# Performance work log

Measured on AMD Instinct MI355X. Metric: run time of the kernel, lower is better.

## Reference

```python
"""Four-layer conditioned hybrid decoder trunk.

Even layers: one combined input projection whose columns are split between a
Griffin recurrent block (width-4 causal depthwise conv + RG-LRU, GeLU gate
branch) and an xLSTM mLSTM matrix-memory block (chunkwise-parallel,
exponential input gate, sigmoid forget gate, running-max stabiliser). The two
head-group outputs are concatenated and mapped back by one output projection.
Odd layers: stick-breaking attention (no softmax, no positional encoding,
strictly causal), swept in 128-query blocks over the causal key prefix.
Every token mixer is followed by a SwiGLU FFN. Every sub-layer is pre-RMSNorm
with adaLN shift/scale/gate from the per-sequence conditioning vector c.

Inputs:  x (BATCH, SEQ, D_MODEL) float32, c (BATCH, D_MODEL) float32, weights.
Output:  (BATCH, SEQ, D_MODEL).
"""
import jax, jax.numpy as jnp
from jax import lax
import numpy as np

D_MODEL = 2048
BATCH = 2
SEQ = 4096
DEPTH = 4

MIX_WIDTH = D_MODEL
EPS = 1e-6
LRU_WIDTH = MIX_WIDTH // 2
LRU_BLOCKS = 8
LRU_BLOCK_W = LRU_WIDTH // LRU_BLOCKS
CONV_W = 4
LRU_C = 8.0
MLSTM_WIDTH = MIX_WIDTH // 2
MLSTM_HEADS = 4
MLSTM_DV = MLSTM_WIDTH // MLSTM_HEADS
MLSTM_DK = MLSTM_DV // 2
MLSTM_QK = MLSTM_HEADS * MLSTM_DK
MLSTM_CHUNK = 128
AB_IN = 2 * LRU_WIDTH + 2 * MLSTM_QK + 2 * MLSTM_WIDTH + 2 * MLSTM_HEADS
SB_HEADS = 16
SB_HEAD_DIM = MIX_WIDTH // SB_HEADS
SB_BLOCK = 128
FFN_HIDDEN = ((8 * D_MODEL // 3 + 255) // 256) * 256


def rmsnorm(x, g):
    xf = x.astype(jnp.float32)
    y = xf * lax.rsqrt(jnp.mean(xf * xf, axis=-1, keepdims=True) + EPS)
    return (y * g.astype(jnp.float32)).astype(x.dtype)


def causal_depthwise_conv(x, w, b):
    C = x.shape[-1]
    y = lax.conv_general_dilated(x, w[:, None, :], window_strides=(1,), padding=[(CONV_W - 1, 0)],
                                 dimension_numbers=("NWC", "WIO", "NWC"), feature_group_count=C)
    return y + b


def _linear_recurrence_combine(e1, e2):
    a1, b1 = e1
    a2, b2 = e2
    return a1 * a2, a2 * b1 + b2


def rglru(x, gate_w, gate_b, lam):
    B, S, _ = x.shape
    xb = x.reshape(B, S, LRU_BLOCKS, LRU_BLOCK_W)
    g = jnp.einsum("bsnd,gnde->gbsne", xb, gate_w).reshape(2, B, S, LRU_WIDTH) + gate_b[:, None, None, :]
    r = jax.nn.sigmoid(g[0])
    i = jax.nn.sigmoid(g[1])
    log_a = LRU_C * r * jax.nn.log_sigmoid(lam)
    a = jnp.exp(log_a)
    u = jnp.sqrt(-jnp.expm1(2.0 * log_a)) * (i * x)
    _, h = lax.associative_scan(_linear_recurrence_combine, (a, u), axis=1)
    return h


def mlstm_chunkwise(q, k, v, ig, fg):
    B, S, H, _ = q.shape
    L = MLSTM_CHUNK
    NC = S // L

    def chunks(t):
        t = t.reshape((B, NC, L, H) + t.shape[3:])
        return jnp.moveaxis(jnp.moveaxis(t, 1, 0), 3, 2)

    qc = chunks(q)
    kc = chunks(k * (MLSTM_DK ** -0.5))
    vc = chunks(v)
    lic = chunks(ig)
    lfc = chunks(jax.nn.log_sigmoid(fg))
    causal = jnp.tril(jnp.ones((L, L), dtype=bool))

    def step(carry, xs):
        C, n, m = carry
        qb, kb, vb, li, lf = xs
        bcum = jnp.cumsum(lf, axis=-1)
        Dm = jnp.where(causal, bcum[..., :, None] - bcum[..., None, :] + li[..., None, :], -jnp.inf)
        m_inter = bcum + m[..., None]
        m_t = jnp.maximum(m_inter, jnp.max(Dm, axis=-1))
        w_intra = jnp.exp(Dm - m_t[..., None])
        w_inter = jnp.exp(m_inter - m_t)
        s = jnp.einsum("bhtd,bhsd->bhts", qb, kb) * w_intra
        num = jnp.einsum("bhts,bhsv->bhtv", s, vb) + w_inter[..., None] * jnp.einsum("bhvd,bhtd->bhtv", C, qb)
        den = jnp.sum(s, axis=-1) + w_inter * jnp.einsum("bhd,bhtd->bht", n, qb)
        h = num / jnp.maximum(jnp.abs(den), jnp.exp(-m_t))[..., None]
        b_last = bcum[..., -1]
        gk = b_last[..., None] - bcum + li
        m_new = jnp.maximum(b_last + m, jnp.max(gk, axis=-1))
        decay = jnp.exp(b_last + m - m_new)
        wk = jnp.exp(gk - m_new[..., None])
        C_new = decay[..., None, None] * C + jnp.einsum("bhs,bhsv,bhsd->bhvd", wk, vb, kb)
        n_new = decay[..., None] * n + jnp.einsum("bhs,bhsd->bhd", wk, kb)
        return (C_new, n_new, m_new), h

    init = (jnp.zeros((B, H, MLSTM_DV, MLSTM_DK), jnp.float32),
            jnp.zeros((B, H, MLSTM_DK), jnp.float32),
            jnp.zeros((B, H), jnp.float32))
    _, hs = lax.scan(step, init, (qc, kc, vc, lic, lfc))
    return jnp.transpose(hs, (1, 0, 3, 2, 4)).reshape(B, S, H, MLSTM_DV)


def rglru_mlstm_mixer(h, w_in, w_out, conv_w, conv_b, gate_w, gate_b, lam, m_gate_b, m_norm_g):
    B, S, _ = h.shape
    f32 = jnp.float32
    proj = (h @ w_in).astype(f32)
    cuts = np.cumsum([LRU_WIDTH, LRU_WIDTH, MLSTM_QK, MLSTM_QK, MLSTM_WIDTH, MLSTM_WIDTH, MLSTM_HEADS])
    xa, ya, q, k, v, o, ig, fg = jnp.split(proj, cuts, axis=-1)
    xa = causal_depthwise_conv(xa, conv_w.astype(f32), conv_b.astype(f32))
    out_a = rglru(xa, gate_w.astype(f32), gate_b.astype(f32), lam.astype(f32)) * jax.nn.gelu(ya)
    mgb = m_gate_b.astype(f32)
    hb = mlstm_chunkwise(q.reshape(B, S, MLSTM_HEADS, MLSTM_DK), k.reshape(B, S, MLSTM_HEADS, MLSTM_DK),
                         v.reshape(B, S, MLSTM_HEADS, MLSTM_DV), ig + mgb[0], fg + mgb[1])
    hb = hb * lax.rsqrt(jnp.mean(hb * hb, axis=-1, keepdims=True) + EPS)
    hb = hb * m_norm_g.astype(f32).reshape(MLSTM_HEADS, MLSTM_DV)
    out_b = hb.reshape(B, S, MLSTM_WIDTH) * jax.nn.sigmoid(o)
    mix = jnp.concatenate([out_a, out_b], axis=-1).astype(h.dtype)
    return mix @ w_out


def _stick_breaking_block(qb, kp, vp, start):
    z = jnp.einsum("bhtd,bhsd->bhts", qb, kp) * (SB_HEAD_DIM ** -0.5)
    t_idx = start + jnp.arange(qb.shape[2])
    s_idx = jnp.arange(kp.shape[2])
    mask = s_idx[None, :] < t_idx[:, None]
    log_omb = jnp.where(mask, -jax.nn.softplus(z), 0.0)
    rev = lax.cumsum(log_omb, axis=3, reverse=True)
    log_A = jax.nn.log_sigmoid(z) + (rev - log_omb)
    A = jnp.where(mask, jnp.exp(log_A), 0.0)
    return jnp.einsum("bhts,bhsd->bhtd", A, vp)


def stick_breaking_mixer(h, w_qkv, w_out):
    B, S, _ = h.shape
    qkv = (h @ w_qkv).astype(jnp.float32).reshape(B, S, 3, SB_HEADS, SB_HEAD_DIM)
    qkv = jnp.transpose(qkv, (2, 0, 3, 1, 4))
    q, k, v = qkv[0], qkv[1], qkv[2]
    outs = []
    for start in range(0, S, SB_BLOCK):
        end = start + SB_BLOCK
        outs.append(_stick_breaking_block(q[:, :, start:end], k[:, :, :end], v[:, :, :end], start))
    o = jnp.concatenate(outs, axis=2)
    o = jnp.transpose(o, (0, 2, 1, 3)).reshape(B, S, SB_HEADS * SB_HEAD_DIM).astype(h.dtype)
    return o @ w_out


def swiglu(h, w1, w3, w2):
    return (jax.nn.silu(h @ w1) * (h @ w3)) @ w2


def setup_inputs(seed: int = 0) -> dict:
    key = jax.random.key(seed)
    ks = jax.random.split(key, 24)
    f32 = jnp.float32
    ne, no = (DEPTH + 1) // 2, DEPTH // 2

    def nrm(k, shape, scale):
        return jax.random.normal(k, shape, f32) * scale

    u = jax.random.uniform(ks[13], (ne, LRU_WIDTH), f32, 0.9, 0.999)
    mlstm_gate_b = jnp.stack([nrm(ks[14], (ne, MLSTM_HEADS), 0.1),
                              jax.random.uniform(ks[15], (ne, MLSTM_HEADS), f32, 3.0, 6.0)], axis=1)
    return {
        "x": nrm(ks[0], (BATCH, SEQ, D_MODEL), 1.0),
        "c": nrm(ks[1], (BATCH, D_MODEL), 1.0),
        "ada_w": nrm(ks[2], (DEPTH, 2, D_MODEL, 3 * D_MODEL), 0.5 * D_MODEL ** -0.5),
        "ada_b": nrm(ks[3], (DEPTH, 2, 3 * D_MODEL), 0.02),
        "norm_g": 1.0 + nrm(ks[4], (DEPTH, 2, D_MODEL), 0.02),
        "final_g": 1.0 + nrm(ks[5], (D_MODEL,), 0.02),
        "ffn_w1": nrm(ks[6], (DEPTH, D_MODEL, FFN_HIDDEN), D_MODEL ** -0.5),
        "ffn_w3": nrm(ks[7], (DEPTH, D_MODEL, FFN_HIDDEN), D_MODEL ** -0.5),
        "ffn_w2": nrm(ks[8], (DEPTH, FFN_HIDDEN, D_MODEL), FFN_HIDDEN ** -0.5),
        "ab_w_in": nrm(ks[9], (ne, D_MODEL, AB_IN), D_MODEL ** -0.5),
        "ab_w_out": nrm(ks[10], (ne, MIX_WIDTH, D_MODEL), MIX_WIDTH ** -0.5),
        "lru_conv_w": nrm(ks[11], (ne, CONV_W, LRU_WIDTH), CONV_W ** -0.5),
        "lru_conv_b": nrm(ks[12], (ne, LRU_WIDTH), 0.02),
        "lru_gate_w": nrm(ks[16], (ne, 2, LRU_BLOCKS, LRU_BLOCK_W, LRU_BLOCK_W), LRU_BLOCK_W ** -0.5),
        "lru_gate_b": nrm(ks[17], (ne, 2, LRU_WIDTH), 0.02),
        "lru_lambda": jnp.log(u) - jnp.log1p(-u),
        "mlstm_gate_b": mlstm_gate_b,
        "mlstm_norm_g": 1.0 + nrm(ks[18], (ne, MLSTM_WIDTH), 0.02),
        "sb_w_qkv": nrm(ks[19], (no, D_MODEL, 3 * SB_HEADS * SB_HEAD_DIM), D_MODEL ** -0.5),
        "sb_w_out": nrm(ks[20], (no, SB_HEADS * SB_HEAD_DIM, D_MODEL), (SB_HEADS * SB_HEAD_DIM) ** -0.5),
    }


def reference(x, c, ada_w, ada_b, norm_g, final_g, ffn_w1, ffn_w3, ffn_w2,
              ab_w_in, ab_w_out, lru_conv_w, lru_conv_b, lru_gate_w, lru_gate_b, lru_lambda,
              mlstm_gate_b, mlstm_norm_g, sb_w_qkv, sb_w_out):
    c_act = jax.nn.silu(c)
    for layer in range(DEPTH):
        j = layer // 2
        shift, scale, gate = jnp.split(c_act @ ada_w[layer, 0] + ada_b[layer, 0], 3, axis=-1)
        hn = rmsnorm(x, norm_g[layer, 0]) * (1.0 + scale[:, None, :]) + shift[:, None, :]
        if layer % 2 == 0:
            y = rglru_mlstm_mixer(hn, ab_w_in[j], ab_w_out[j], lru_conv_w[j], lru_conv_b[j],
                                  lru_gate_w[j], lru_gate_b[j], lru_lambda[j],
                                  mlstm_gate_b[j], mlstm_norm_g[j])
        else:
            y = stick_breaking_mixer(hn, sb_w_qkv[j], sb_w_out[j])
        x = x + gate[:, None, :] * y
        shift, scale, gate = jnp.split(c_act @ ada_w[layer, 1] + ada_b[layer, 1], 3, axis=-1)
        hn = rmsnorm(x, norm_g[layer, 1]) * (1.0 + scale[:, None, :]) + shift[:, None, :]
        x = x + gate[:, None, :] * swiglu(hn, ffn_w1[layer], ffn_w3[layer], ffn_w2[layer])
    return rmsnorm(x, final_g)
```

## Files before the change

### kernel.hip

```cpp
#include <hip/hip_runtime.h>
#include <cstdio>
#include <cstdint>

constexpr int NWAVES = 8;
constexpr int BATCH = 2, SEQ = 4096, DM = 2048, DEPTH = 4, M = BATCH * SEQ;
constexpr int LRU_W = 1024, NBLK = 8, BW = 128;
constexpr int MLW = 1024, MH = 4, DV = 256, DK = 128, MQK = 512, CH = 128, NCH = SEQ / CH;
constexpr int AB_IN = 5128, AB_IN_PAD = 5376;
constexpr int SBH = 16, SBD = 128;
constexpr int FF = 5632;
constexpr float EPS = 1e-6f;
constexpr float LOG2E = 1.4426950408889634f, LN2 = 0.6931471805599453f;

constexpr size_t MiB = 1u << 20;
constexpr size_t WS_CTL = 0, CTL_ZERO_BYTES = 1 * MiB;
constexpr size_t WS_MOD = 1 * MiB;
constexpr size_t WS_WABIN = 2 * MiB;
constexpr size_t WS_WABOUT = 44 * MiB;
constexpr size_t WS_WQKV = 60 * MiB;
constexpr size_t WS_WSBO = 108 * MiB;
constexpr size_t WS_W13 = 124 * MiB;
constexpr size_t WS_W2 = 300 * MiB;
constexpr size_t WS_HN = 388 * MiB;
constexpr size_t WS_P0 = 420 * MiB;
constexpr size_t WS_IG = 516 * MiB;
constexpr size_t WS_MIX = 517 * MiB;
constexpr size_t WS_ACT = 549 * MiB;
constexpr size_t WS_DC = 637 * MiB;
constexpr size_t WS_CIN = 669 * MiB;
constexpr size_t WS_SMALL = 685 * MiB;
constexpr size_t WS_HLOC = 686 * MiB;
constexpr size_t WS_PCUM = 718 * MiB;
// ... 343 lines not shown
            if (og + 1u == (tg + 1u) * nx) xb_add(&bar[XB_TOPGEN], 1u);
            else XB_SPIN(xb_ld(&bar[XB_TOPGEN]) == tg, bar);
            __builtin_amdgcn_fence(__ATOMIC_ACQUIRE, "agent");
            xb_add(&bar[XB_XGEN(b.x)], 1u);
            asm volatile("s_waitcnt vmcnt(0)" ::: "memory");
        } else {
            XB_SPIN(xb_ld(&bar[XB_XGEN(b.x)]) == gen, bar);
            __builtin_amdgcn_fence(__ATOMIC_ACQUIRE, "agent");
            asm volatile("s_waitcnt vmcnt(0)" ::: "memory");
        }
    }
    __syncthreads();
}


struct Args { const float* in[20]; float* out; unsigned char* ws; };
typedef const __attribute__((address_space(4))) Args* KArgs;

__device__ __forceinline__ void transpose_item(const float* W, int K, int N, bf16* WT, int mode, LAS float* scr, int item, int lane) {
    const int nblk = (N + 31) / 32, kb = item / nblk, nb = item % nblk, k0 = 64 * kb, n0 = 32 * nb;
    const int nn = n0 + (lane & 31); const bool ok = nn < N;
#pragma unroll 8
    for (int i = 0; i < 32; ++i) { const int kk = 2 * i + (lane >> 5); scr[kk * 33 + (lane & 31)] = ok ? W[(size_t)(k0 + kk) * N + nn] : 0.f; }
    LDS_WAIT(); asm volatile("" ::: "memory");
    const int c = lane & 7;
    int r0 = n0; if (mode) r0 = 256 * (n0 >> 7) + (n0 & 127) + (mode == 2 ? 128 : 0);
#pragma unroll
    for (int j = 0; j < 4; ++j) { const int n = (lane >> 3) + 8 * j; const LAS float* s = scr + (8 * c) * 33 + n;
        v4u o; o.x = pk2(s[0 * 33], s[1 * 33]); o.y = pk2(s[2 * 33], s[3 * 33]); o.z = pk2(s[4 * 33], s[5 * 33]); o.w = pk2(s[6 * 33], s[7 * 33]);
        if (n0 + n < N) *(GAS v4u*)(WT + (size_t)(r0 + n) * K + k0 + 8 * c) = o; }
    LDS_WAIT(); asm volatile("" ::: "memory");
}

__device__ __forceinline__ void p0_prologue(KArgs args, LAS unsigned char* lds, int tid, int lane, int wave, int vcu, int G) {
    unsigned char* ws = args->ws;
    const int bx = blockIdx.x;
    if (bx < 192) {
        LAS float* cs = (LAS float*)lds;
        LAS float* red = (LAS float*)(lds + 16384);
        const float* c = args->in[1];
        for (int i = tid; i < 4096; i += 512) { const float v = c[i]; cs[i] = v / (1.f + __expf(-v)); }
        __syncthreads();
        const int mat = bx / 24, cg = bx % 24;
        const float* Wp = args->in[2] + (size_t)mat * 2048 * 6144 + cg * 256 + lane * 4;
        f32x4 a0 = {0.f, 0.f, 0.f, 0.f}, a1 = {0.f, 0.f, 0.f, 0.f};
        const int kbeg = wave * 256;
#pragma unroll 8
        for (int k = kbeg; k < kbeg + 256; ++k) { const f32x4 w = *(const GAS f32x4*)(Wp + (size_t)k * 6144); const float c0 = cs[k], c1 = cs[2048 + k]; a0 += c0 * w; a1 += c1 * w; }
        *(LAS f32x4*)(red + (wave * 2 + 0) * 256 + lane * 4) = a0; *(LAS f32x4*)(red + (wave * 2 + 1) * 256 + lane * 4) = a1;
        __syncthreads();
        { const int b = tid >> 8, col = tid & 255; float s = args->in[3][mat * 6144 + cg * 256 + col];
#pragma unroll
          for (int w = 0; w < 8; ++w) s += red[(w * 2 + b) * 256 + col];
          ((float*)(ws + WS_MOD))[(mat * 2 + b) * 6144 + cg * 256 + col] = s; }
        __syncthreads();
    }
    LAS float* scr = (LAS float*)(lds + wave * 16384);
    const int gw = vcu * NWAVES + wave, NGW = G * NWAVES;
    constexpr int I_ABIN = 32 * 161, I_SQ = 32 * 64, I_QKV = 32 * 192, I_W1 = 32 * 176, I_W2 = 88 * 64;
    constexpr int NITEMS = 2 * (I_ABIN + 2 * I_SQ + I_QKV) + 4 * (2 * I_W1 + I_W2) + 256;
    for (int it = gw; it < NITEMS; it += NGW) {
        int r = it;
        if (r < 2 * I_ABIN) { const int j = r / I_ABIN; transpose_item(args->in[9] + (size_t)j * 2048 * AB_IN, 2048, AB_IN, (bf16*)(ws + WS_WABIN) + (size_t)j * AB_IN_PAD * 2048, 0, scr, r % I_ABIN, lane); continue; } r -= 2 * I_ABIN;
        if (r < 2 * I_SQ) { const int j = r / I_SQ; transpose_item(args->in[10] + (size_t)j * 2048 * 2048, 2048, 2048, (bf16*)(ws + WS_WABOUT) + (size_t)j * 2048 * 2048, 0, scr, r % I_SQ, lane); continue; } r -= 2 * I_SQ;
        if (r < 2 * I_QKV) { const int j = r / I_QKV; transpose_item(args->in[18] + (size_t)j * 2048 * 6144, 2048, 6144, (bf16*)(ws + WS_WQKV) + (size_t)j * 6144 * 2048, 0, scr, r % I_QKV, lane); continue; } r -= 2 * I_QKV;
        if (r < 2 * I_SQ) { const int j = r / I_SQ; transpose_item(args->in[19] + (size_t)j * 2048 * 2048, 2048, 2048, (bf16*)(ws + WS_WSBO) + (size_t)j * 2048 * 2048, 0, scr, r % I_SQ, lane); continue; } r -= 2 * I_SQ;
// ... 90 lines not shown
    LAS float* KS = (LAS float*)(lds + 65536);
    LAS float* sm = (LAS float*)(lds + SM_OFF); LAS float *s_li = sm, *s_lf = sm + 128, *s_bc = sm + 256, *s_g = sm + 384, *s_sc = sm + 768;
    const size_t rowbase = (size_t)b * SEQ + c * CH; const int uidx = (b * MH + h) * NCH + c;
    if (tid < 128) { s_li[tid] = P.IG[(rowbase + tid) * 4 + h] + P.mgb[h]; s_lf[tid] = logsigmoidf_(P.FG[(rowbase + tid) * 4 + h] + P.mgb[MH + h]); }
    __syncthreads();
    if (tid == 0) { float acc = 0.f, G = -INFINITY; for (int s = 0; s < 128; ++s) { acc += s_lf[s]; s_bc[s] = acc; const float g = s_li[s] - acc; s_g[s] = g; G = fmaxf(G, g); } s_sc[0] = G; s_sc[1] = acc; }
    __syncthreads();
    { const float G = s_sc[0]; const int s = tid >> 2, q = tid & 3; const float w = __expf(s_g[s] - G);
      const bf16* vp = P.Vm + (rowbase + s) * MLW + h * DV;
#pragma unroll
      for (int i = 0; i < 8; ++i) { const int ch = q + 4 * i; *(LAS v4u*)(VS + s * 256 + ch * 8) = *(const GAS v4u*)(vp + ch * 8); }
      const bf16* kp = P.Km + (rowbase + s) * MQK + h * DK + q * 32;
#pragma unroll
      for (int i = 0; i < 4; ++i) { const v4u kk = *(const GAS v4u*)(kp + i * 8); LAS float* d = KS + s * 128 + q * 32 + i * 8;
          d[0] = w * bflo(kk.x); d[1] = w * bfhi(kk.x); d[2] = w * bflo(kk.y); d[3] = w * bfhi(kk.y); d[4] = w * bflo(kk.z); d[5] = w * bfhi(kk.z); d[6] = w * bflo(kk.w); d[7] = w * bfhi(kk.w); } }
    __syncthreads();
    { const int d = tid & 127, vg = tid >> 7;
      float* dc = P.DC + ((size_t)uidx * DV + vg * 64) * DK + d;
#pragma unroll 1
      for (int i = 0; i < 64; ++i) { const LAS bf16* vcol = VS + vg * 64 + i; float acc = 0.f;
#pragma unroll 8
          for (int s = 0; s < 128; ++s) acc += KS[s * 128 + d] * bf2f(vcol[s * 256]);
          dc[(size_t)i * DK] = acc; }
      if (tid < 128) { float a = 0.f; for (int s = 0; s < 128; ++s) a += KS[s * 128 + tid]; P.DN[uidx * DK + tid] = a; }
      if (tid == 0) { P.MLOC[uidx] = s_sc[1] + s_sc[0]; P.BLAST[uidx] = s_sc[1]; } }
    __syncthreads();
}

__device__ __forceinline__ void mx2_mlstm(const MixP& P, LAS unsigned char* lds, int tid, int gtid, int NT) {
    LAS float* sm = (LAS float*)(lds + SM_OFF); LAS float *s_dec = sm, *s_scl = sm + 256, *s_min = sm + 512;
    if (tid < 8) { float m = 0.f; for (int k = 0; k < NCH; ++k) { const int u = tid * NCH + k; s_min[u] = m; const float bl = P.BLAST[u], ml = P.MLOC[u]; const float mn = fmaxf(bl + m, ml);
        s_dec[u] = __expf(bl + m - mn); s_scl[u] = __expf(ml - mn); m = mn; } }
    __syncthreads();
    for (int e = gtid; e < 8 * DV * DK; e += NT) { const int chain = e / (DV * DK), idx = e % (DV * DK); float cv = 0.f;
        for (int k = 0; k < NCH; ++k) { const int u = chain * NCH + k; const size_t o = (size_t)u * (DV * DK) + idx; P.CIN[o] = f2bf(cv); cv = s_dec[u] * cv + s_scl[u] * P.DC[o]; } }
    if (gtid < 8 * DK) { const int chain = gtid / DK, d = gtid % DK; float nv = 0.f;
        for (int k = 0; k < NCH; ++k) { const int u = chain * NCH + k; P.NIN[u * DK + d] = nv; nv = s_dec[u] * nv + s_scl[u] * P.DN[u * DK + d]; } }
    if (gtid < 256) P.MIN[gtid] = s_min[gtid];
    __syncthreads();
}

__device__ __forceinline__ void mx3_mlstm_unit(const MixP& P, LAS unsigned char* lds, int tid, int lane, int wave, int b, int h, int c) {
    constexpr int SS = 129, KSTR = 130;
    LAS float* S = (LAS float*)lds;
    LAS bf16* QS = (LAS bf16*)(lds + 66048);
    LAS bf16* KSb = (LAS bf16*)(lds + 66048 + 32768);
    LAS float* sm = (LAS float*)(lds + SM_OFF); LAS float *s_li = sm, *s_lf = sm + 128, *s_bc = sm + 256, *s_g = sm + 384, *s_M = sm + 512, *s_dn = sm + 640, *s_wi = sm + 768, *s_nin = sm + 896;
    const size_t rowbase = (size_t)b * SEQ + c * CH; const int uidx = (b * MH + h) * NCH + c;
    const float m_in = P.MIN[uidx];
    if (tid < 128) { s_li[tid] = P.IG[(rowbase + tid) * 4 + h] + P.mgb[h]; s_lf[tid] = logsigmoidf_(P.FG[(rowbase + tid) * 4 + h] + P.mgb[MH + h]); s_nin[tid] = P.NIN[uidx * DK + tid]; }
    { const int s = tid >> 2, q = tid & 3;
      const bf16* qp = P.Qm + (rowbase + s) * MQK + h * DK + q * 32; const bf16* kp = P.Km + (rowbase + s) * MQK + h * DK + q * 32;
#pragma unroll
      for (int i = 0; i < 4; ++i) { *(LAS v4u*)(QS + s * 128 + q * 32 + i * 8) = *(const GAS v4u*)(qp + i * 8);
          const v4u kk = *(const GAS v4u*)(kp + i * 8); LAS unsigned* kd = (LAS unsigned*)(KSb + s * KSTR + q * 32 + i * 8); kd[0] = kk.x; kd[1] = kk.y; kd[2] = kk.z; kd[3] = kk.w; } }
    __syncthreads();
    if (tid == 0) { float acc = 0.f, cm = m_in; for (int s = 0; s < 128; ++s) { acc += s_lf[s]; s_bc[s] = acc; const float g = s_li[s] - acc; s_g[s] = g; cm = fmaxf(cm, g); s_M[s] = cm; s_wi[s] = __expf(m_in - cm); } }
    __syncthreads();
    { const int s = tid & 127, tg = tid >> 7;
      const float gs = s_g[s]; const LAS unsigned* krow = (const LAS unsigned*)(KSb + s * KSTR);
#pragma unroll 1
      for (int i = 0; i < 32; ++i) { const int t = tg * 32 + i; float acc = 0.f; const LAS unsigned* qrow = (const LAS unsigned*)(QS + t * 128);
#pragma unroll 8
          for (int d2 = 0; d2 < 64; ++d2) { const unsigned qp = qrow[d2], kp = krow[d2]; acc += bflo(qp) * bflo(kp) + bfhi(qp) * bfhi(kp); }
          S[t * SS + s] = (s <= t) ? acc * __expf(gs - s_M[t]) : 0.f; } }
    __syncthreads();
    if (tid < 128) { const int t = tid; float den = 0.f; for (int s = 0; s < 128; ++s) den += S[t * SS + s];
        float qn = 0.f; for (int d = 0; d < 128; ++d) qn += bf2f(QS[t * 128 + d]) * s_nin[d];
        den += s_wi[t] * qn; const float mt = s_bc[t] + s_M[t]; s_dn[t] = 1.f / fmaxf(fabsf(den), __expf(-mt)); }
    __syncthreads();
// ... 28 lines not shown
        const size_t rowbase = (size_t)b * SEQ;
        { const unsigned qp = *(const GAS unsigned*)(Q + (rowbase + t) * DM + h * SBD + 2 * lane); qs[2 * lane] = bflo(qp); qs[2 * lane + 1] = bfhi(qp); }
        LDS_WAIT();
        float o0 = 0.f, o1 = 0.f, carry = 0.f;
        for (int kb = (t - 1) >> 6; kb >= 0 && t > 0; --kb) {
            const int s = kb * 64 + lane; const bool valid = s < t;
            const bf16* kp = K + (rowbase + s) * DM + h * SBD;
            float z = 0.f;
#pragma unroll
            for (int i = 0; i < 16; ++i) { const v4u kk = *(const GAS v4u*)(kp + i * 8); const LAS float* qq = qs + i * 8;
                z += qq[0] * bflo(kk.x) + qq[1] * bfhi(kk.x) + qq[2] * bflo(kk.y) + qq[3] * bfhi(kk.y) + qq[4] * bflo(kk.z) + qq[5] * bfhi(kk.z) + qq[6] * bflo(kk.w) + qq[7] * bfhi(kk.w); }
            const float sp = valid ? (fmaxf(z, 0.f) + __builtin_amdgcn_logf(1.f + __builtin_amdgcn_exp2f(-fabsf(z)))) : 0.f;
            float x = sp;
#pragma unroll
            for (int off = 1; off < 64; off <<= 1) { const float y = __shfl_down(x, off); if (lane + off < 64) x += y; }
            const float R = x + carry; carry += __shfl(x, 0);
            const float A = valid ? __builtin_amdgcn_exp2f(z - R) : 0.f;
            const bf16* vp = V + (rowbase + kb * 64) * DM + h * SBD + 2 * lane;
            for (int l = 0; l < 64; ++l) { const float a = __shfl(A, l); const unsigned pr = *(const GAS unsigned*)(vp + (size_t)l * DM); o0 += a * bflo(pr); o1 += a * bfhi(pr); }
        }
        *(GAS unsigned*)(O + (rowbase + t) * DM + h * SBD + 2 * lane) = pk2(o0, o1);
    }
}

namespace sba {
typedef float f32x16 __attribute__((ext_vector_type(16)));
typedef short v4i16_t __attribute__((ext_vector_type(4)));
typedef float f32x2_t __attribute__((ext_vector_type(2))); typedef __bf16 bf16x2_t __attribute__((ext_vector_type(2)));
__device__ __forceinline__ unsigned cvtpk_s(float lo, float hi) { f32x2_t v = {lo, hi}; bf16x2_t b = __builtin_convertvector(v, bf16x2_t); return __builtin_bit_cast(unsigned, b); }
__device__ __forceinline__ int img_off(int row, int ch) { return 256 * row + 16 * (ch ^ (((row & 3) << 2) | ((row >> 2) & 3))); }
__device__ __forceinline__ v4i16_t vtr(const LAS unsigned char* p) { return __builtin_amdgcn_ds_read_tr16_b64_v4i16((LAS v4i16_t*)p); }

__device__ __forceinline__ void sb_weights(f32x16& p, float& carry, int hi) {
    float sp[16];
#pragma unroll
    for (int r = 0; r < 16; ++r) { const float z = p[r]; const float l = __builtin_amdgcn_logf(1.f + __builtin_amdgcn_exp2f(-__builtin_fabsf(z))); sp[r] = __builtin_fmaxf(z, 0.f) + l; }
    float E[4], Od[4];
#pragma unroll
    for (int m = 0; m < 4; ++m) { sp[4 * m + 2] += sp[4 * m + 3]; sp[4 * m + 1] += sp[4 * m + 2]; sp[4 * m] += sp[4 * m + 1];
        const unsigned tv = __float_as_uint(sp[4 * m]); auto rr = __builtin_amdgcn_permlane32_swap(tv, tv, false, false); E[m] = __uint_as_float(rr[0]); Od[m] = __uint_as_float(rr[1]); }
    float SP[4]; SP[3] = carry; SP[2] = SP[3] + (E[3] + Od[3]); SP[1] = SP[2] + (E[2] + Od[2]); SP[0] = SP[1] + (E[1] + Od[1]); carry = SP[0] + (E[0] + Od[0]);
    const float f0 = (hi == 0) ? 1.f : 0.f;
#pragma unroll
    for (int m = 0; m < 4; ++m) { const float off = SP[m] + f0 * Od[m];
#pragma unroll
        for (int i = 0; i < 4; ++i) { const int r = 4 * m + i; p[r] = __builtin_amdgcn_exp2f(p[r] - (sp[r] + off)); } }
}
__device__ __forceinline__ void sb_mask(f32x16& p, int lim  ) {
#pragma unroll
    for (int r = 0; r < 16; ++r) p[r] = ((r & 3) + 8 * (r >> 2) < lim) ? p[r] : -INFINITY;
}

__device__ __forceinline__ void attn_unit(const bf16* Q, const bf16* K, const bf16* V, bf16* O, LAS unsigned char* lds, int tid, int b, int h, int qb) {
    const int lane = tid & 63, wave = __builtin_amdgcn_readfirstlane(tid >> 6), r32 = lane & 31, hi = lane >> 5;
    const size_t rowbase = (size_t)b * SEQ; const int q0 = qb * 256, Qw = q0 + 32 * wave, t = Qw + r32;
    bf16x8 qf[8];
    { const bf16* qp = Q + (rowbase + t) * DM + h * SBD + hi * 8;
#pragma unroll
      for (int d = 0; d < 8; ++d) qf[d] = *(const GAS bf16x8*)(qp + d * 16); }
    f32x16 o[4];
#pragma unroll
    for (int i = 0; i < 4; ++i)
#pragma unroll
        for (int r = 0; r < 16; ++r) o[i][r] = 0.f;
    float carry = 0.f;
    const int NT = 4 * qb + 4;
    const int sr = tid >> 4, sc = tid & 15;
    const GAS unsigned char* kg = (const GAS unsigned char*)(K + rowbase * DM + h * SBD); const GAS unsigned char* vg = (const GAS unsigned char*)(V + rowbase * DM + h * SBD);
    const unsigned goff = (unsigned)(sr * DM + sc * 8) * 2u;
    const int w0 = img_off(sr, sc), w1 = img_off(sr + 32, sc);
    v4u sk0, sk1, sv0, sv1;
#define SB_LOAD(kt) do { const unsigned o_ = goff + (unsigned)(kt) * (64u * DM * 2u); sk0 = *(const GAS v4u*)(kg + o_); sk1 = *(const GAS v4u*)(kg + o_ + 32u * DM * 2u); sv0 = *(const GAS v4u*)(vg + o_); sv1 = *(const GAS v4u*)(vg + o_ + 32u * DM * 2u); } while (0)
#define SB_WRITE(buf) do { LAS unsigned char* kb_ = lds + (buf) * 16384; LAS unsigned char* vb_ = lds + 32768 + (buf) * 16384; *(LAS v4u*)(kb_ + w0) = sk0; *(LAS v4u*)(kb_ + w1) = sk1; *(LAS v4u*)(vb_ + w0) = sv0; *(LAS v4u*)(vb_ + w1) = sv1; } while (0)
    const int krt = ((r32 & 3) << 2) | ((r32 >> 2) & 3);
    const int i16 = lane & 15, q4 = i16 >> 2, p4 = i16 & 3, gb = (lane >> 4) & 1;
    const int vlow0 = ((2 * gb + (p4 >> 1)) ^ hi), vlow1 = vlow0 ^ 2;
    const int vrow0 = 256 * (4 * hi + q4) + 8 * (p4 & 1);
    SB_LOAD(NT - 1); SB_WRITE(0); __syncthreads();
    for (int it = 0; it < NT; ++it) {
        const int kt = NT - 1 - it, buf = it & 1, key0 = kt * 64;
        if (it + 1 < NT) SB_LOAD(kt - 1);
        const bool skip = key0 >= Qw + 31, full = key0 + 63 < Qw;
        if (!skip) {
            const LAS unsigned char* Kb = lds + buf * 16384; const LAS unsigned char* Vb = lds + 32768 + buf * 16384;
            f32x16 p0, p1;
#pragma unroll
            for (int r = 0; r < 16; ++r) { p0[r] = 0.f; p1[r] = 0.f; }
#pragma unroll
            for (int d = 0; d < 8; ++d) { const int off = 256 * r32 + 16 * ((2 * d + hi) ^ krt);
                const bf16x8 k0 = *(const LAS bf16x8*)(Kb + off), k1 = *(const LAS bf16x8*)(Kb + off + 8192);
                p0 = __builtin_amdgcn_mfma_f32_32x32x16_bf16(k0, qf[d], p0, 0, 0, 0); p1 = __builtin_amdgcn_mfma_f32_32x32x16_bf16(k1, qf[d], p1, 0, 0, 0); }
            bf16x8 af[2][2];
#define SB_PACK(P, u) do { _Pragma("unroll") for (int s = 0; s < 2; ++s) { v4u aw; aw.x = cvtpk_s(P[8 * s], P[8 * s + 1]); aw.y = cvtpk_s(P[8 * s + 2], P[8 * s + 3]); aw.z = cvtpk_s(P[8 * s + 4], P[8 * s + 5]); aw.w = cvtpk_s(P[8 * s + 6], P[8 * s + 7]); af[u][s] = __builtin_bit_cast(bf16x8, aw); } } while (0)
            if (!full) { sb_mask(p1, t - key0 - 32 - 4 * hi); sb_mask(p0, t - key0 - 4 * hi); }
            sb_weights(p1, carry, hi); SB_PACK(p1, 1); __builtin_amdgcn_sched_barrier(0); sb_weights(p0, carry, hi); SB_PACK(p0, 0);
#undef SB_PACK
            __builtin_amdgcn_sched_barrier(0);
#pragma unroll
// ... 241 lines not shown
        float qa[4], qh[4];
#pragma unroll
        for (int m = 0; m < 4; ++m) { float A = 1.f, H = 0.f;
#pragma unroll
            for (int i = 0; i < 4; ++i) { const int r = 4 * m + i, tt = 32 * tb + 8 * m + 4 * hi + i;
                const float rg = sig_fast(ar[eb][r] + br), ig = sig_fast(ai[eb][r] + bi); const float a = __builtin_amdgcn_exp2f(rg * ls8); const float mult = __builtin_amdgcn_sqrtf(fmaxf(1.f - a * a, 0.f));
                const float u = mult * (ig * XC[tt * 128 + e]); H = a * H + u; A = A * a; ar[eb][r] = H; ai[eb][r] = A; }
            qa[m] = A; qh[m] = H; }
        float PA = 1.f, PH = 0.f;
#pragma unroll
        for (int m = 0; m < 4; ++m) { float ea, oa, eh_, oh; swap_pair(qa[m], ea, oa); swap_pair(qh[m], eh_, oh);
            const float pa_odd = ea * PA, ph_odd = ea * PH + eh_;
            const float ma = hi ? pa_odd : PA, mh = hi ? ph_odd : PH;
#pragma unroll
            for (int i = 0; i < 4; ++i) { const int r = 4 * m + i; ar[eb][r] += ai[eb][r] * mh; ai[eb][r] *= ma; }
            PA = oa * pa_odd; PH = oa * ph_odd + oh; }
        BA[eb] = PA; BH[eb] = PH;
        if (hi == 0) { s_agg[(tb * 128 + e) * 2] = PA; s_agg[(tb * 128 + e) * 2 + 1] = PH; }
    }
    __syncthreads();
#pragma unroll
    for (int eb = 0; eb < 2; ++eb) {
        const int e = 64 * eh + 32 * eb + r32, chn = n * 128 + e;
        float CA = 1.f, CHh = 0.f;
        for (int t2 = 0; t2 < tb; ++t2) { const float a = s_agg[(t2 * 128 + e) * 2], h = s_agg[(t2 * 128 + e) * 2 + 1]; CHh = a * CHh + h; CA = CA * a; }
#pragma unroll
        for (int r = 0; r < 16; ++r) { const int tt = 32 * tb + (r & 3) + 8 * (r >> 2) + 4 * hi; const size_t o = (rowbase + t0 + tt) * LRU_W + chn;
            P.HLOC[o] = ar[eb][r] + ai[eb][r] * CHh; P.PCUM[o] = ai[eb][r] * CA; }
        if (tb == 3 && hi == 0) { P.AGGP[(b * NCH + c) * LRU_W + chn] = BA[eb] * CA; P.AGGH[(b * NCH + c) * LRU_W + chn] = BA[eb] * CHh + BH[eb]; }
    }
    __syncthreads();
}

__device__ __forceinline__ void mx2_carry(const MixP& P, float* CARRY, int gtid) {
    if (gtid < BATCH * LRU_W) { const int b = gtid >> 10, chn = gtid & 1023; float carry = 0.f;
        for (int c = 0; c < NCH; ++c) { const int o = (b * NCH + c) * LRU_W + chn; CARRY[o] = carry; carry = P.AGGP[o] * carry + P.AGGH[o]; } }
}
__device__ __forceinline__ void mx3_unit(const MixP& P, const float* CARRY, int tid, int b, int c, int tq) {
    typedef float f32x2v __attribute__((ext_vector_type(2)));
    const int chn = 2 * tid; const f32x2v cr = *(const GAS f32x2v*)(CARRY + (b * NCH + c) * LRU_W + chn);
    const size_t row0 = (size_t)b * SEQ + c * CH + tq * 32;
#pragma unroll 4
    for (int i = 0; i < 32; ++i) { const size_t row = row0 + i; const f32x2v h = *(const GAS f32x2v*)(P.HLOC + row * LRU_W + chn), p = *(const GAS f32x2v*)(P.PCUM + row * LRU_W + chn);
        const unsigned yy = *(const GAS unsigned*)(P.YA + row * LRU_W + chn);
        *(GAS unsigned*)(P.MIX + row * DM + chn) = pk2((h.x + p.x * cr.x) * gelu_tanh(bflo(yy)), (h.y + p.y * cr.y) * gelu_tanh(bfhi(yy))); }
}
}
#ifndef MX1R_UNIT
#define MX1R_UNIT rgl::mx1_unit
#endif
#ifndef MX1M_UNIT
#define MX1M_UNIT mls::mx1_unit
#endif
#ifndef MX3M_UNIT
#define MX3M_UNIT mls::mx3_unit
#endif

__device__ __forceinline__ KArgs fresh_args() { KArgs p = (KArgs)__builtin_amdgcn_kernarg_segment_ptr(); asm volatile("" : "+s"(p)); return p; }
__device__ __forceinline__ void fill_mixp(MixP& P, KArgs ap, unsigned char* ws, int j) {
    P.XA = (const float*)(ws + WS_P0); P.YA = (const bf16*)(ws + WS_P0 + 32 * MiB); P.Qm = (const bf16*)(ws + WS_P0 + 48 * MiB); P.Km = (const bf16*)(ws + WS_P0 + 56 * MiB);
    P.Vm = (const bf16*)(ws + WS_P0 + 64 * MiB); P.Om = (const bf16*)(ws + WS_P0 + 80 * MiB); P.IG = (const float*)(ws + WS_IG); P.FG = (const float*)(ws + WS_IG + 128 * 1024); P.MIX = (bf16*)(ws + WS_MIX);
    P.conv_w = ap->in[11] + (size_t)j * 4 * LRU_W; P.conv_b = ap->in[12] + (size_t)j * LRU_W; P.gate_w = ap->in[13] + (size_t)j * 2 * NBLK * BW * BW; P.gate_b = ap->in[14] + (size_t)j * 2 * LRU_W;
    P.lam = ap->in[15] + (size_t)j * LRU_W; P.mgb = ap->in[16] + (size_t)j * 2 * MH; P.mng = ap->in[17] + (size_t)j * MLW;
    P.DC = (float*)(ws + WS_DC); P.CIN = (bf16*)(ws + WS_CIN); P.DN = (float*)(ws + WS_SMALL); P.NIN = (float*)(ws + WS_SMALL + 128 * 1024); P.MLOC = (float*)(ws + WS_SMALL + 256 * 1024);
    P.BLAST = (float*)(ws + WS_SMALL + 257 * 1024); P.MIN = (float*)(ws + WS_SMALL + 258 * 1024); P.HLOC = (float*)(ws + WS_HLOC); P.PCUM = (float*)(ws + WS_PCUM);
    P.AGGP = (float*)(ws + WS_AGG); P.AGGH = (float*)(ws + WS_AGG + 256 * 1024); P.HTMP = (float*)(ws + WS_HTMP);
}
__global__ void __launch_bounds__(NWAVES * 64, 2) fwd_kernel(Args args) {
    extern __shared__ __attribute__((aligned(16))) unsigned char lds_raw[];
    LAS unsigned char* lds = (LAS unsigned char*)lds_raw;
    const int tid0 = threadIdx.x; const int wave_s = __builtin_amdgcn_readfirstlane(tid0 >> 6);
    const int G = gridDim.x, bx = blockIdx.x; const int vcu = (G % 8 == 0) ? (bx % 8) * (G / 8) + bx / 8 : bx;
    const int NGW = G * NWAVES;
#define FRESH() const int tid = fresh_tid(wave_s), lane = tid & 63, wave = __builtin_amdgcn_readfirstlane(tid >> 6), gw = vcu * NWAVES + wave; (void)lane; (void)gw; const KArgs ap = fresh_args(); unsigned char* const ws = ap->ws; (void)ws
    volatile LAS unsigned* MISC = (volatile LAS unsigned*)(lds + MISC_OFF);
    if (tid0 < 64) MISC[tid0] = 0u;
    __syncthreads();
    XcdBarrier bar = xcd_barrier_post((unsigned*)(args.ws + WS_CTL) + CW_BAR, MISC + 8);
#define GRID_BAR() do { XcdBarrier b2_ = bar; asm volatile("" : "+s"(b2_.x)); asm volatile("" : "+s"(b2_.bar)); xcd_barrier(b2_); } while (0)

    { FRESH(); p0_prologue(ap, lds, tid, lane, wave, vcu, G); }
    GRID_BAR();

    for (int layer = 0; layer < DEPTH; ++layer) {
        const int j = layer >> 1;
        { FRESH(); norm_phase((layer == 0) ? ap->in[0] : ap->out, ap->in[4] + (size_t)(layer * 2 + 0) * DM, (const float*)(ws + WS_MOD) + (size_t)(layer * 2 + 0) * 2 * 6144, (bf16*)(ws + WS_HN), lane, gw, NGW); }
        GRID_BAR();
        if ((layer & 1) == 0) {
            { FRESH(); pg8::Gemm g{(const bf16*)(ws + WS_HN), (const bf16*)(ws + WS_WABIN) + (size_t)j * AB_IN_PAD * 2048, M, AB_IN_PAD, DM}; pg8::StaticOrder S; S.init(M, AB_IN_PAD, G, bx);
              pg8::EpiInProj E{(float*)(ws + WS_P0), (bf16*)(ws + WS_P0 + 32 * MiB), (bf16*)(ws + WS_P0 + 48 * MiB), (bf16*)(ws + WS_P0 + 56 * MiB), (bf16*)(ws + WS_P0 + 64 * MiB), (bf16*)(ws + WS_P0 + 80 * MiB),
                               (float*)(ws + WS_IG), (float*)(ws + WS_IG + 128 * 1024), 0.08838834764831845f};
              pg8::gemm_phase<pg8::EpiInProj, pg8::StaticOrder, PG8_ALIGN, PG8_SP2>(lds, g, S, E, tid); }
            GRID_BAR();
            { FRESH(); MixP P; fill_mixp(P, ap, ws, j);
              for (int u = vcu; u < 768; u += G) {
                if (u < 256) MX1M_UNIT(P, lds, tid, u >> 7, (u >> 5) & 3, u & 31);
                else { const int r = u - 256; MX1R_UNIT(P, (const bf16*)(ws + WS_WGT) + (size_t)j * 16 * 16384, lds, tid, r >> 8, (r >> 5) & 7, r & 31); }
            } }
            GRID_BAR();
            { FRESH(); MixP P; fill_mixp(P, ap, ws, j); mx2_mlstm(P, lds, tid, vcu * 512 + tid, G * 512); rgl::mx2_carry(P, (float*)(ws + WS_CARRY), vcu * 512 + tid); }
            GRID_BAR();
            { FRESH(); MixP P; fill_mixp(P, ap, ws, j);
              for (int u = vcu; u < 512; u += G) {
                if (u < 256) MX3M_UNIT(P, lds, tid, u >> 7, (u >> 5) & 3, u & 31);
                else { const int r = u - 256; rgl::mx3_unit(P, (const float*)(ws + WS_CARRY), tid, r >> 7, (r >> 2) & 31, r & 3); }
            } }
            GRID_BAR();
        } else {
            { FRESH(); pg8::Gemm g{(const bf16*)(ws + WS_HN), (const bf16*)(ws + WS_WQKV) + (size_t)j * 6144 * 2048, M, 6144, DM}; pg8::StaticOrder S; S.init(M, 6144, G, bx);
              pg8::EpiBf16Split E{(bf16*)(ws + WS_P0), DM, DM, (size_t)M * DM, 0.08838834764831845f * LOG2E};
              pg8::gemm_phase<pg8::EpiBf16Split, pg8::StaticOrder, PG8_ALIGN, PG8_SP2>(lds, g, S, E, tid); }
            GRID_BAR();
            { FRESH(); sba::attn_phase((const bf16*)(ws + WS_P0), (const bf16*)(ws + WS_P0) + (size_t)M * DM, (const bf16*)(ws + WS_P0) + (size_t)2 * M * DM, (bf16*)(ws + WS_MIX), lds, tid, vcu, G); }
            GRID_BAR();
        }
        { FRESH(); const bf16* Bt = ((layer & 1) == 0) ? (const bf16*)(ws + WS_WABOUT) + (size_t)j * 2048 * 2048 : (const bf16*)(ws + WS_WSBO) + (size_t)j * 2048 * 2048;
          pg8::Gemm g{(const bf16*)(ws + WS_MIX), Bt, M, DM, DM}; pg8::StaticOrder S; S.init(M, DM, G, bx);
          pg8::EpiResid E{(layer == 0) ? ap->in[0] : ap->out, ap->out, (const float*)(ws + WS_MOD) + (size_t)(layer * 2 + 0) * 2 * 6144 + 4096};
          pg8::gemm_phase<pg8::EpiResid, pg8::StaticOrder, PG8_ALIGN, PG8_SP2>(lds, g, S, E, tid); }
        GRID_BAR();
        { FRESH(); norm_phase(ap->out, ap->in[4] + (size_t)(layer * 2 + 1) * DM, (const float*)(ws + WS_MOD) + (size_t)(layer * 2 + 1) * 2 * 6144, (bf16*)(ws + WS_HN), lane, gw, NGW); }
        GRID_BAR();
        { FRESH(); pg8::Gemm g{(const bf16*)(ws + WS_HN), (const bf16*)(ws + WS_W13) + (size_t)layer * 2 * FF * 2048, M, 2 * FF, DM}; pg8::StaticOrder S; S.init(M, 2 * FF, G, bx);
          pg8::EpiSwiGLU E{(bf16*)(ws + WS_ACT)};
          pg8::gemm_phase<pg8::EpiSwiGLU, pg8::StaticOrder, PG8_ALIGN, PG8_SP2>(lds, g, S, E, tid); }
        GRID_BAR();
        { FRESH(); pg8::Gemm g{(const bf16*)(ws + WS_ACT), (const bf16*)(ws + WS_W2) + (size_t)layer * 2048 * FF, M, DM, FF}; pg8::StaticOrder S; S.init(M, DM, G, bx);
          pg8::EpiResid E{ap->out, ap->out, (const float*)(ws + WS_MOD) + (size_t)(layer * 2 + 1) * 2 * 6144 + 4096};
          pg8::gemm_phase<pg8::EpiResid, pg8::StaticOrder, PG8_ALIGN, PG8_SP2>(lds, g, S, E, tid); }
        GRID_BAR();
    }
    { FRESH(); final_norm_phase(ap->out, ap->in[5], ap->out, lane, gw, NGW); }
}

extern "C" void kernel_launch(void* const* d_in, const int* in_sizes, int n_in, void* d_out, int out_size, void* d_ws, size_t ws_size, hipStream_t stream) {
    static int grid = 0;
    if (grid == 0) {
        if (n_in != 20 || in_sizes[0] != M * DM || out_size != M * DM || ws_size < WS_END) { fprintf(stderr, "kernel_launch: unexpected shapes: n_in %d in0 %d out %d ws %zu (need %zu); nothing launched\n", n_in, n_in > 0 ? in_sizes[0] : -1, out_size, ws_size, (size_t)WS_END); grid = -1; return; }
        int dev = 0, cus = 0, per_cu = 0;
        if (hipGetDevice(&dev) != hipSuccess || hipDeviceGetAttribute(&cus, hipDeviceAttributeMultiprocessorCount, dev) != hipSuccess) { fprintf(stderr, "kernel_launch: device query failed\n"); grid = -1; return; }
        if (hipFuncSetAttribute((const void*)fwd_kernel, hipFuncAttributeMaxDynamicSharedMemorySize, LDS_BYTES) != hipSuccess) { fprintf(stderr, "kernel_launch: hipFuncSetAttribute failed\n"); grid = -1; return; }
        if (hipOccupancyMaxActiveBlocksPerMultiprocessor(&per_cu, (const void*)fwd_kernel, NWAVES * 64, LDS_BYTES) != hipSuccess || per_cu < 1)
            fprintf(stderr, "kernel_launch: note: occupancy query reports %d workgroups per CU\n", per_cu);
        (void)hipGetLastError();
        grid = cus;
    }
    if (grid < 0) return;
    if (hipMemsetAsync((char*)d_ws + WS_CTL, 0, CTL_ZERO_BYTES, stream) != hipSuccess) { fprintf(stderr, "kernel_launch: memset failed\n"); return; }
    Args a{};
    for (int i = 0; i < 20; ++i) a.in[i] = (const float*)d_in[i];
    a.out = (float*)d_out; a.ws = (unsigned char*)d_ws;
    hipLaunchKernelGGL(fwd_kernel, dim3(grid), dim3(NWAVES * 64), LDS_BYTES, stream, a);
    const hipError_t le = hipPeekAtLastError();
    if (le != hipSuccess) fprintf(stderr, "kernel_launch: launch failed: %s\n", hipGetErrorName(le));
}
```

Baseline: 4.442 ms.

## Rewrite stick-breaking weights multiplicatively and register-batch chunk-carry scans

The stick-breaking weight computation moves from log-space softplus prefix sums with exp2 to a product form, sigmoid times a cumulative product of 1/(1+e). This replaces the log and extra exp per element with a reciprocal and multiplies, at the risk of underflow over long prefixes. The mLSTM and RG-LRU inter-chunk carry scans now load all chunk values into registers before the serial recurrence, and the mLSTM one handles two elements per thread. The diff also adds an unused register-based transpose helper and a REPMASK phase-repeat macro, which is off by default.

Result: faster. 4.288 ms (-3.5%).

```diff
diff --git a/kernel.hip b/kernel.hip
--- a/kernel.hip
+++ b/kernel.hip
@@ -1,3 +1,4 @@
+#define REPMASK 0
 #include <hip/hip_runtime.h>
 #include <cstdio>
 #include <cstdint>
@@ -407,6 +408,21 @@
     LDS_WAIT(); asm volatile("" ::: "memory");
 }
 
+__device__ __forceinline__ void transpose_item2(const float* W, int K, int N, bf16* WT, int mode, int item, int lane) {
+    const int nblk = (N + 255) / 256, kb = item / nblk, nb = item % nblk, k0 = 32 * kb, n = 256 * nb + 4 * lane;
+    if (n >= N) return;
+    int r0 = n; if (mode) r0 = 256 * (n >> 7) + (n & 127) + (mode == 2 ? 128 : 0);
+    const float* src = W + (size_t)k0 * N + n; bf16* dst = WT + (size_t)r0 * K + k0;
+#pragma unroll
+    for (int kk = 0; kk < 4; ++kk) {
+        f32x4 v[8];
+#pragma unroll
+        for (int j = 0; j < 8; ++j) v[j] = *(const GAS f32x4*)(src + (size_t)(8 * kk + j) * N);
+#pragma unroll
+        for (int i = 0; i < 4; ++i) { v4u o; o.x = pk2(v[0][i], v[1][i]); o.y = pk2(v[2][i], v[3][i]); o.z = pk2(v[4][i], v[5][i]); o.w = pk2(v[6][i], v[7][i]); *(GAS v4u*)(dst + (size_t)i * K + 8 * kk) = o; }
+    }
+}
+
 __device__ __forceinline__ void p0_prologue(KArgs args, LAS unsigned char* lds, int tid, int lane, int wave, int vcu, int G) {
     unsigned char* ws = args->ws;
     const int bx = blockIdx.x;
@@ -563,10 +579,20 @@
     if (tid < 8) { float m = 0.f; for (int k = 0; k < NCH; ++k) { const int u = tid * NCH + k; s_min[u] = m; const float bl = P.BLAST[u], ml = P.MLOC[u]; const float mn = fmaxf(bl + m, ml);
         s_dec[u] = __expf(bl + m - mn); s_scl[u] = __expf(ml - mn); m = mn; } }
     __syncthreads();
-    for (int e = gtid; e < 8 * DV * DK; e += NT) { const int chain = e / (DV * DK), idx = e % (DV * DK); float cv = 0.f;
-        for (int k = 0; k < NCH; ++k) { const int u = chain * NCH + k; const size_t o = (size_t)u * (DV * DK) + idx; P.CIN[o] = f2bf(cv); cv = s_dec[u] * cv + s_scl[u] * P.DC[o]; } }
-    if (gtid < 8 * DK) { const int chain = gtid / DK, d = gtid % DK; float nv = 0.f;
-        for (int k = 0; k < NCH; ++k) { const int u = chain * NCH + k; P.NIN[u * DK + d] = nv; nv = s_dec[u] * nv + s_scl[u] * P.DN[u * DK + d]; } }
+    typedef float f32x2v __attribute__((ext_vector_type(2)));
+    for (int e2 = gtid; e2 < 8 * DV * DK / 2; e2 += NT) { const int chain = e2 / (DV * DK / 2), idx = (e2 % (DV * DK / 2)) * 2;
+        const float* dcp = P.DC + (size_t)chain * NCH * (DV * DK) + idx; bf16* cip = P.CIN + (size_t)chain * NCH * (DV * DK) + idx;
+        f32x2v d[NCH];
+#pragma unroll
+        for (int k = 0; k < NCH; ++k) d[k] = *(const GAS f32x2v*)(dcp + (size_t)k * (DV * DK));
+        float c0 = 0.f, c1 = 0.f;
+#pragma unroll
+        for (int k = 0; k < NCH; ++k) { const int u = chain * NCH + k; *(GAS unsigned*)(cip + (size_t)k * (DV * DK)) = pk2(c0, c1); const float dd = s_dec[u], sc = s_scl[u]; c0 = dd * c0 + sc * d[k].x; c1 = dd * c1 + sc * d[k].y; } }
+    if (gtid < 8 * DK) { const int chain = gtid / DK, dd_ = gtid % DK; float nv = 0.f; float dn[NCH];
+#pragma unroll
+        for (int k = 0; k < NCH; ++k) dn[k] = P.DN[(chain * NCH + k) * DK + dd_];
+#pragma unroll
+        for (int k = 0; k < NCH; ++k) { const int u = chain * NCH + k; P.NIN[u * DK + dd_] = nv; nv = s_dec[u] * nv + s_scl[u] * dn[k]; } }
     if (gtid < 256) P.MIN[gtid] = s_min[gtid];
     __syncthreads();
 }
@@ -661,19 +687,18 @@
 __device__ __forceinline__ v4i16_t vtr(const LAS unsigned char* p) { return __builtin_amdgcn_ds_read_tr16_b64_v4i16((LAS v4i16_t*)p); }
 
 __device__ __forceinline__ void sb_weights(f32x16& p, float& carry, int hi) {
-    float sp[16];
-#pragma unroll
-    for (int r = 0; r < 16; ++r) { const float z = p[r]; const float l = __builtin_amdgcn_logf(1.f + __builtin_amdgcn_exp2f(-__builtin_fabsf(z))); sp[r] = __builtin_fmaxf(z, 0.f) + l; }
+    float w[16];
+#pragma unroll
+    for (int r = 0; r < 16; ++r) { const float e = __builtin_amdgcn_exp2f(__builtin_fminf(p[r], 100.f)); p[r] = e; w[r] = __builtin_amdgcn_rcpf(1.f + e); }
     float E[4], Od[4];
 #pragma unroll
-    for (int m = 0; m < 4; ++m) { sp[4 * m + 2] += sp[4 * m + 3]; sp[4 * m + 1] += sp[4 * m + 2]; sp[4 * m] += sp[4 * m + 1];
-        const unsigned tv = __float_as_uint(sp[4 * m]); auto rr = __builtin_amdgcn_permlane32_swap(tv, tv, false, false); E[m] = __uint_as_float(rr[0]); Od[m] = __uint_as_float(rr[1]); }
-    float SP[4]; SP[3] = carry; SP[2] = SP[3] + (E[3] + Od[3]); SP[1] = SP[2] + (E[2] + Od[2]); SP[0] = SP[1] + (E[1] + Od[1]); carry = SP[0] + (E[0] + Od[0]);
-    const float f0 = (hi == 0) ? 1.f : 0.f;
-#pragma unroll
-    for (int m = 0; m < 4; ++m) { const float off = SP[m] + f0 * Od[m];
-#pragma unroll
-        for (int i = 0; i < 4; ++i) { const int r = 4 * m + i; p[r] = __builtin_amdgcn_exp2f(p[r] - (sp[r] + off)); } }
+    for (int m = 0; m < 4; ++m) { w[4 * m + 2] *= w[4 * m + 3]; w[4 * m + 1] *= w[4 * m + 2]; w[4 * m] *= w[4 * m + 1];
+        const unsigned tv = __float_as_uint(w[4 * m]); auto rr = __builtin_amdgcn_permlane32_swap(tv, tv, false, false); E[m] = __uint_as_float(rr[0]); Od[m] = __uint_as_float(rr[1]); }
+    float SP[4]; SP[3] = carry; SP[2] = SP[3] * (E[3] * Od[3]); SP[1] = SP[2] * (E[2] * Od[2]); SP[0] = SP[1] * (E[1] * Od[1]); carry = SP[0] * (E[0] * Od[0]);
+#pragma unroll
+    for (int m = 0; m < 4; ++m) { const float off = hi ? SP[m] : SP[m] * Od[m];
+#pragma unroll
+        for (int i = 0; i < 4; ++i) { const int r = 4 * m + i; p[r] = (p[r] * off) * w[r]; } }
 }
 __device__ __forceinline__ void sb_mask(f32x16& p, int lim  ) {
 #pragma unroll
@@ -692,7 +717,7 @@
     for (int i = 0; i < 4; ++i)
 #pragma unroll
         for (int r = 0; r < 16; ++r) o[i][r] = 0.f;
-    float carry = 0.f;
+    float carry = 1.f;
     const int NT = 4 * qb + 4;
     const int sr = tid >> 4, sc = tid & 15;
     const GAS unsigned char* kg = (const GAS unsigned char*)(K + rowbase * DM + h * SBD); const GAS unsigned char* vg = (const GAS unsigned char*)(V + rowbase * DM + h * SBD);
@@ -1000,9 +1025,14 @@
     __syncthreads();
 }
 
-__device__ __forceinline__ void mx2_carry(const MixP& P, float* CARRY, int gtid) {
-    if (gtid < BATCH * LRU_W) { const int b = gtid >> 10, chn = gtid & 1023; float carry = 0.f;
-        for (int c = 0; c < NCH; ++c) { const int o = (b * NCH + c) * LRU_W + chn; CARRY[o] = carry; carry = P.AGGP[o] * carry + P.AGGH[o]; } }
+__device__ __forceinline__ void mx2_carry(const MixP& P, float* CARRY, int gtid, int NT) {
+    const int g2 = NT - 1 - gtid;
+    if (g2 < BATCH * LRU_W) { const int b = g2 >> 10, chn = g2 & 1023; float ap[NCH], ah[NCH];
+#pragma unroll
+        for (int c = 0; c < NCH; ++c) { const int o = (b * NCH + c) * LRU_W + chn; ap[c] = P.AGGP[o]; ah[c] = P.AGGH[o]; }
+        float carry = 0.f;
+#pragma unroll
+        for (int c = 0; c < NCH; ++c) { CARRY[(b * NCH + c) * LRU_W + chn] = carry; carry = ap[c] * carry + ah[c]; } }
 }
 __device__ __forceinline__ void mx3_unit(const MixP& P, const float* CARRY, int tid, int b, int c, int tq) {
     typedef float f32x2v __attribute__((ext_vector_type(2)));
@@ -1014,6 +1044,10 @@
         *(GAS unsigned*)(P.MIX + row * DM + chn) = pk2((h.x + p.x * cr.x) * gelu_tanh(bflo(yy)), (h.y + p.y * cr.y) * gelu_tanh(bfhi(yy))); }
 }
 }
+#ifndef REPMASK
+#define REPMASK 0
+#endif
+#define PHASE_REP(bit) for (int rep_ = 0; rep_ <= ((REPMASK >> (bit)) & 1); ++rep_)
 #ifndef MX1R_UNIT
 #define MX1R_UNIT rgl::mx1_unit
 #endif
@@ -1047,52 +1081,60 @@
     XcdBarrier bar = xcd_barrier_post((unsigned*)(args.ws + WS_CTL) + CW_BAR, MISC + 8);
 #define GRID_BAR() do { XcdBarrier b2_ = bar; asm volatile("" : "+s"(b2_.x)); asm volatile("" : "+s"(b2_.bar)); xcd_barrier(b2_); } while (0)
 
-    { FRESH(); p0_prologue(ap, lds, tid, lane, wave, vcu, G); }
-    GRID_BAR();
+PHASE_REP(0) {     { FRESH(); p0_prologue(ap, lds, tid, lane, wave, vcu, G); }
+    GRID_BAR(); }
 
     for (int layer = 0; layer < DEPTH; ++layer) {
         const int j = layer >> 1;
+PHASE_REP(1) {
         { FRESH(); norm_phase((layer == 0) ? ap->in[0] : ap->out, ap->in[4] + (size_t)(layer * 2 + 0) * DM, (const float*)(ws + WS_MOD) + (size_t)(layer * 2 + 0) * 2 * 6144, (bf16*)(ws + WS_HN), lane, gw, NGW); }
-        GRID_BAR();
+        GRID_BAR(); }
         if ((layer & 1) == 0) {
+PHASE_REP(2) {
             { FRESH(); pg8::Gemm g{(const bf16*)(ws + WS_HN), (const bf16*)(ws + WS_WABIN) + (size_t)j * AB_IN_PAD * 2048, M, AB_IN_PAD, DM}; pg8::StaticOrder S; S.init(M, AB_IN_PAD, G, bx);
               pg8::EpiInProj E{(float*)(ws + WS_P0), (bf16*)(ws + WS_P0 + 32 * MiB), (bf16*)(ws + WS_P0 + 48 * MiB), (bf16*)(ws + WS_P0 + 56 * MiB), (bf16*)(ws + WS_P0 + 64 * MiB), (bf16*)(ws + WS_P0 + 80 * MiB),
                                (float*)(ws + WS_IG), (float*)(ws + WS_IG + 128 * 1024), 0.08838834764831845f};
               pg8::gemm_phase<pg8::EpiInProj, pg8::StaticOrder, PG8_ALIGN, PG8_SP2>(lds, g, S, E, tid); }
-            GRID_BAR();
+            GRID_BAR(); }
+PHASE_REP(3) {
             { FRESH(); MixP P; fill_mixp(P, ap, ws, j);
               for (int u = vcu; u < 768; u += G) {
                 if (u < 256) MX1M_UNIT(P, lds, tid, u >> 7, (u >> 5) & 3, u & 31);
                 else { const int r = u - 256; MX1R_UNIT(P, (const bf16*)(ws + WS_WGT) + (size_t)j * 16 * 16384, lds, tid, r >> 8, (r >> 5) & 7, r & 31); }
             } }
-            GRID_BAR();
-            { FRESH(); MixP P; fill_mixp(P, ap, ws, j); mx2_mlstm(P, lds, tid, vcu * 512 + tid, G * 512); rgl::mx2_carry(P, (float*)(ws + WS_CARRY), vcu * 512 + tid); }
-            GRID_BAR();
+            GRID_BAR(); }
+PHASE_REP(4) {
+            { FRESH(); MixP P; fill_mixp(P, ap, ws, j); mx2_mlstm(P, lds, tid, vcu * 512 + tid, G * 512); rgl::mx2_carry(P, (float*)(ws + WS_CARRY), vcu * 512 + tid, G * 512); }
+            GRID_BAR(); }
+PHASE_REP(5) {
             { FRESH(); MixP P; fill_mixp(P, ap, ws, j);
               for (int u = vcu; u < 512; u += G) {
                 if (u < 256) MX3M_UNIT(P, lds, tid, u >> 7, (u >> 5) & 3, u & 31);
                 else { const int r = u - 256; rgl::mx3_unit(P, (const float*)(ws + WS_CARRY), tid, r >> 7, (r >> 2) & 31, r & 3); }
             } }
-            GRID_BAR();
+            GRID_BAR(); }
         } else {
+PHASE_REP(6) {
             { FRESH(); pg8::Gemm g{(const bf16*)(ws + WS_HN), (const bf16*)(ws + WS_WQKV) + (size_t)j * 6144 * 2048, M, 6144, DM}; pg8::StaticOrder S; S.init(M, 6144, G, bx);
               pg8::EpiBf16Split E{(bf16*)(ws + WS_P0), DM, DM, (size_t)M * DM, 0.08838834764831845f * LOG2E};
               pg8::gemm_phase<pg8::EpiBf16Split, pg8::StaticOrder, PG8_ALIGN, PG8_SP2>(lds, g, S, E, tid); }
-            GRID_BAR();
-            { FRESH(); sba::attn_phase((const bf16*)(ws + WS_P0), (const bf16*)(ws + WS_P0) + (size_t)M * DM, (const bf16*)(ws + WS_P0) + (size_t)2 * M * DM, (bf16*)(ws + WS_MIX), lds, tid, vcu, G); }
-            GRID_BAR();
+            GRID_BAR(); }
+PHASE_REP(7) {             { FRESH(); sba::attn_phase((const bf16*)(ws + WS_P0), (const bf16*)(ws + WS_P0) + (size_t)M * DM, (const bf16*)(ws + WS_P0) + (size_t)2 * M * DM, (bf16*)(ws + WS_MIX), lds, tid, vcu, G); }
+            GRID_BAR(); }
         }
         { FRESH(); const bf16* Bt = ((layer & 1) == 0) ? (const bf16*)(ws + WS_WABOUT) + (size_t)j * 2048 * 2048 : (const bf16*)(ws + WS_WSBO) + (size_t)j * 2048 * 2048;
           pg8::Gemm g{(const bf16*)(ws + WS_MIX), Bt, M, DM, DM}; pg8::StaticOrder S; S.init(M, DM, G, bx);
           pg8::EpiResid E{(layer == 0) ? ap->in[0] : ap->out, ap->out, (const float*)(ws + WS_MOD) + (size_t)(layer * 2 + 0) * 2 * 6144 + 4096};
           pg8::gemm_phase<pg8::EpiResid, pg8::StaticOrder, PG8_ALIGN, PG8_SP2>(lds, g, S, E, tid); }
         GRID_BAR();
+PHASE_REP(1) {
         { FRESH(); norm_phase(ap->out, ap->in[4] + (size_t)(layer * 2 + 1) * DM, (const float*)(ws + WS_MOD) + (size_t)(layer * 2 + 1) * 2 * 6144, (bf16*)(ws + WS_HN), lane, gw, NGW); }
-        GRID_BAR();
+        GRID_BAR(); }
+PHASE_REP(8) {
         { FRESH(); pg8::Gemm g{(const bf16*)(ws + WS_HN), (const bf16*)(ws + WS_W13) + (size_t)layer * 2 * FF * 2048, M, 2 * FF, DM}; pg8::StaticOrder S; S.init(M, 2 * FF, G, bx);
           pg8::EpiSwiGLU E{(bf16*)(ws + WS_ACT)};
           pg8::gemm_phase<pg8::EpiSwiGLU, pg8::StaticOrder, PG8_ALIGN, PG8_SP2>(lds, g, S, E, tid); }
-        GRID_BAR();
+        GRID_BAR(); }
         { FRESH(); pg8::Gemm g{(const bf16*)(ws + WS_ACT), (const bf16*)(ws + WS_W2) + (size_t)layer * 2048 * FF, M, DM, FF}; pg8::StaticOrder S; S.init(M, DM, G, bx);
           pg8::EpiResid E{ap->out, ap->out, (const float*)(ws + WS_MOD) + (size_t)(layer * 2 + 1) * 2 * 6144 + 4096};
           pg8::gemm_phase<pg8::EpiResid, pg8::StaticOrder, PG8_ALIGN, PG8_SP2>(lds, g, S, E, tid); }
```
